# Kernel tuning notes

Measured on AMD Instinct MI355X. Metric: run time of the kernel, lower is better.

The kernel has to match this reference:

```python
import math
import jax, jax.numpy as jnp
from jax import lax

D_MODEL = 1024
BATCH = 16
SEQ = 256
DEPTH = 2
DEC_BATCH = 8
DEC_SEQ = 4096
PAST_LEN = 256

GRID_W = 64
EPS = 1e-6
GATE_FLOOR = 1e-30
GDN_HEADS = 4
GDN_DK = 64
GDN_DV = 64
GDN_CONV = 5
GDN_CHUNK = 64
GDN_QK = GDN_HEADS * GDN_DK
GDN_W = GDN_HEADS * GDN_DV
GDN_CONV_CH = 2 * GDN_QK + GDN_W
HG_HEADS = 4
HG_DK = 64
HG_DV = 64
HG_CHUNK = 64
HG_QK = HG_HEADS * HG_DK
HG_W = HG_HEADS * HG_DV
MLA_HEADS = 4
MLA_Q_RANK = 384
MLA_KV_RANK = 256
MLA_NOPE = 128
MLA_ROPE = 64
MLA_DV = 128
MLA_QK = MLA_NOPE + MLA_ROPE
MLA_W = MLA_HEADS * MLA_DV
ROPE_BASE = 10000.0
Q_BLOCK = 128
MIX_W = GDN_W + HG_W + MLA_W
IN_SIZES = (GDN_QK, GDN_QK, GDN_W, GDN_W, 2 * GDN_HEADS, 2 * GDN_HEADS,
            HG_QK, HG_W, 2 * HG_QK, HG_W,
            MLA_Q_RANK, MLA_KV_RANK, MLA_ROPE)
IN_DIM = sum(IN_SIZES)
D_FF = -(-8 * D_MODEL // (3 * 256)) * 256


F32 = jnp.float32


def _split(x, sizes):
    out, off = [], 0
    for s in sizes:
        out.append(x[..., off:off + s])
        off += s
    return out


def rmsnorm(x, w):
    xf = x.astype(F32)
    y = xf * lax.rsqrt(jnp.mean(xf * xf, axis=-1, keepdims=True) + EPS)
    return (y * w.astype(F32)).astype(x.dtype)


def l2norm(x):
    return x * lax.rsqrt(jnp.sum(x * x, axis=-1, keepdims=True) + EPS)


def centred_dwconv(x, w):
    k = w.shape[-1]
    return lax.conv_general_dilated(
        x, w.T[:, None, :].astype(x.dtype), window_strides=(1,),
        padding=[(k // 2, k // 2)], dimension_numbers=('NWC', 'WIO', 'NWC'),
        feature_group_count=x.shape[-1])


def axial_rope(n):
    rows = n // GRID_W
    row = jnp.repeat(jnp.arange(rows, dtype=F32), GRID_W)
    col = jnp.tile(jnp.arange(GRID_W, dtype=F32), rows)
    nf = MLA_ROPE // 4
    inv = ROPE_BASE ** (-jnp.arange(nf, dtype=F32) / nf)
    ang = jnp.stack([row[:, None] * inv, col[:, None] * inv], axis=1)
    return jnp.cos(ang), jnp.sin(ang)


def apply_rope(x, cos, sin):
    xs = x.astype(F32).reshape(x.shape[:-1] + (2, 2, MLA_ROPE // 4))
    x1, x2 = xs[..., 0, :], xs[..., 1, :]
    out = jnp.stack([x1 * cos - x2 * sin, x2 * cos + x1 * sin], axis=-2)
    return out.reshape(x.shape).astype(x.dtype)


def _heads_first(t, n_chunks, chunk):
    b, _, h = t.shape[:3]
    t = t.reshape((b, n_chunks, chunk, h) + t.shape[3:])
    return t.transpose((0, 3, 1, 2) + tuple(range(4, t.ndim)))


def gdn_scan(q, k, v, g, beta, s0):
    bsz, t_len, h, dk = q.shape
    dv = v.shape[-1]
    c = GDN_CHUNK
    n = t_len // c
    qb = _heads_first(q * dk ** -0.5, n, c)
    kb = _heads_first(k, n, c)
    vb = _heads_first(v, n, c)
    gc = jnp.cumsum(_heads_first(g, n, c), axis=-1)
    bt = _heads_first(beta, n, c)[..., None]
    idx = jnp.arange(c)
    incl = idx[:, None] >= idx[None, :]
    strict = idx[:, None] > idx[None, :]
    diff = gc[..., :, None] - gc[..., None, :]
    decay = jnp.where(incl, jnp.exp(jnp.where(incl, diff, 0.0)), 0.0)
    k_beta = kb * bt
    m = jnp.where(strict, jnp.einsum('bhnik,bhnjk->bhnij', k_beta, kb) * decay, 0.0)
    a_mat = m + jnp.eye(c, dtype=m.dtype)
    rhs = jnp.concatenate([vb * bt, k_beta * jnp.exp(gc)[..., None]], axis=-1)
    sol = lax.linalg.triangular_solve(a_mat, rhs, left_side=True, lower=True, unit_diagonal=True)
    u, w = sol[..., :dv], sol[..., dv:]
    att = jnp.where(incl, jnp.einsum('bhnik,bhnjk->bhnij', qb, kb) * decay, 0.0)
    q_dec = qb * jnp.exp(gc)[..., None]
    k_tail = kb * jnp.exp(gc[..., -1:] - gc)[..., None]
    g_last = jnp.exp(gc[..., -1])

    def step(s, xs):
        att_i, u_i, w_i, qd_i, kt_i, gl_i = xs
        v_new = u_i - jnp.einsum('bhck,bhkv->bhcv', w_i, s)
        o = jnp.einsum('bhck,bhkv->bhcv', qd_i, s) + jnp.einsum('bhij,bhjv->bhiv', att_i, v_new)
        s = s * gl_i[..., None, None] + jnp.einsum('bhck,bhcv->bhkv', kt_i, v_new)
        return s, o

    xs = tuple(jnp.moveaxis(a, 2, 0) for a in (att, u, w, q_dec, k_tail, g_last))
    s_fin, o = lax.scan(step, s0.astype(F32), xs)
    return o.transpose(1, 0, 3, 2, 4).reshape(bsz, t_len, h, dv), s_fin


def hgrn_scan(q, k, v, logf, s0):
    bsz, t_len, h, _ = q.shape
    dv = v.shape[-1]
    c = HG_CHUNK
    n = t_len // c
    idx = jnp.arange(c)
    causal = (idx[:, None] >= idx[None, :])[:, :, None]

    def step(s, xs):
        qc, kc, vc, lf = xs
        bc = jnp.cumsum(lf, axis=2)
        diff = bc[:, :, :, None, :] - bc[:, :, None, :, :]
        dec = jnp.where(causal, jnp.exp(jnp.where(causal, diff, 0.0)), 0.0)
        att = jnp.einsum('bhtk,bhtsk,bhsk->bhts', qc, dec, kc)
        o = jnp.einsum('bhts,bhsv->bhtv', att, vc) + jnp.einsum('bhtk,bhkv->bhtv', qc * jnp.exp(bc), s)
        bl = bc[:, :, -1, :]
        s = s * jnp.exp(bl)[..., None] + jnp.einsum('bhsk,bhsv->bhkv', kc * jnp.exp(bl[:, :, None, :] - bc), vc)
        return s, o

    xs = tuple(jnp.moveaxis(_heads_first(a, n, c), 2, 0) for a in (q, k, v, logf))
    s_fin, o = lax.scan(step, s0.astype(F32), xs)
    return o.transpose(1, 0, 3, 2, 4).reshape(bsz, t_len, h, dv), s_fin


def _flip(t):
    return jnp.flip(t, axis=1)


def gdn_mixer(q, k, v, z, a, b, conv_w, a_log, dt_bias, norm_w, s_fwd, s_bwd):
    bsz, t_len, _ = q.shape
    qkv = jax.nn.silu(centred_dwconv(jnp.concatenate([q, k, v], axis=-1), conv_w)).astype(F32)
    q, k, v = _split(qkv, (GDN_QK, GDN_QK, GDN_W))
    q = l2norm(q.reshape(bsz, t_len, GDN_HEADS, GDN_DK))
    k = l2norm(k.reshape(bsz, t_len, GDN_HEADS, GDN_DK))
    v = v.reshape(bsz, t_len, GDN_HEADS, GDN_DV)
    a = a.astype(F32).reshape(bsz, t_len, 2, GDN_HEADS)
    b = b.astype(F32).reshape(bsz, t_len, 2, GDN_HEADS)
    g = -jnp.exp(a_log.astype(F32)) * jax.nn.softplus(a + dt_bias.astype(F32))
    beta = jax.nn.sigmoid(b)
    o_f, sf = gdn_scan(q, k, v, g[:, :, 0], beta[:, :, 0], s_fwd)
    o_b, sb = gdn_scan(_flip(q), _flip(k), _flip(v), _flip(g[:, :, 1]), _flip(beta[:, :, 1]), s_bwd)
    o = o_f + _flip(o_b)
    o = rmsnorm(o, norm_w) * jax.nn.silu(z.astype(F32).reshape(bsz, t_len, GDN_HEADS, GDN_DV))
    return o.reshape(bsz, t_len, GDN_W), sf, sb


def hgrn_mixer(q, i, f, g, lb, norm_w, s_fwd, s_bwd):
    bsz, t_len, _ = q.shape
    q = q.astype(F32).reshape(bsz, t_len, HG_HEADS, HG_DK)
    v = i.astype(F32).reshape(bsz, t_len, HG_HEADS, HG_DV)
    f = f.astype(F32).reshape(bsz, t_len, 2, HG_HEADS, HG_DK)
    lb = lb.astype(F32).reshape(HG_HEADS, HG_DK)
    gate = lb + (1.0 - lb) * jax.nn.sigmoid(f)
    logf = jnp.log(jnp.maximum(gate, GATE_FLOOR))
    k = (1.0 - lb) * jax.nn.sigmoid(-f)
    o_f, sf = hgrn_scan(q, k[:, :, 0], v, logf[:, :, 0], s_fwd)
    o_b, sb = hgrn_scan(_flip(q), _flip(k[:, :, 1]), _flip(v), _flip(logf[:, :, 1]), s_bwd)
    o = o_f + _flip(o_b)
    o = rmsnorm(o, norm_w) * jax.nn.sigmoid(g.astype(F32).reshape(bsz, t_len, HG_HEADS, HG_DV))
    return o.reshape(bsz, t_len, HG_W), sf, sb


def mla_keys(c_kv, k_rope, w_ukv):
    bsz, s_len, _ = c_kv.shape
    kv = (c_kv @ w_ukv).reshape(bsz, s_len, MLA_HEADS, MLA_NOPE + MLA_DV)
    k = jnp.concatenate([kv[..., :MLA_NOPE],
                         jnp.broadcast_to(k_rope[:, :, None, :], (bsz, s_len, MLA_HEADS, MLA_ROPE))], axis=-1)
    return k, kv[..., MLA_NOPE:]


def blocked_attention(q, k, v):
    bsz, t_len, h, dq = q.shape
    nb = t_len // Q_BLOCK
    scale = dq ** -0.5
    qb = q.reshape(bsz, nb, Q_BLOCK, h, dq).transpose(1, 0, 2, 3, 4)

    def one_block(qi):
        s = jnp.einsum('bqhd,bshd->bhqs', qi, k, preferred_element_type=F32) * scale
        p = jax.nn.softmax(s, axis=-1)
        return jnp.einsum('bhqs,bshd->bqhd', p.astype(v.dtype), v)

    o = lax.map(one_block, qb)
    return o.transpose(1, 0, 2, 3, 4).reshape(bsz, t_len, h, v.shape[-1])


def trunk_layer(x, cond, p, gdn_s0, hgrn_s0, rope, ctx_ckv, ctx_kr):
    bsz, t_len, _ = x.shape
    mod = (jax.nn.silu(cond) @ p['w_ada'] + p['b_ada'])[:, None, :]
    sh1, sc1, gt1, sh2, sc2, gt2 = jnp.split(mod, 6, axis=-1)
    h = rmsnorm(x, p['g_pre_mix']) * (1.0 + sc1) + sh1
    (gq, gk, gv, gz, ga, gb, hq, hi, hf, hg, mcq, mckv, mkr) = _split(h @ p['w_in'], IN_SIZES)
    o_gdn, gsf, gsb = gdn_mixer(gq, gk, gv, gz, ga, gb, p['gdn_conv_w'], p['gdn_a_log'],
                                p['gdn_dt_bias'], p['gdn_norm_w'], gdn_s0[:, 0], gdn_s0[:, 1])
    o_hg, hsf, hsb = hgrn_mixer(hq, hi, hf, hg, p['hgrn_lb'], p['hgrn_norm_w'],
                                hgrn_s0[:, 0], hgrn_s0[:, 1])
    q = (rmsnorm(mcq, p['mla_q_norm_w']) @ p['mla_w_uq']).reshape(bsz, t_len, MLA_HEADS, MLA_QK)
    c_kv = rmsnorm(mckv, p['mla_kv_norm_w'])
    if rope is None:
        k, v = mla_keys(c_kv, mkr, p['mla_w_ukv'])
    else:
        cos, sin = rope
        q = jnp.concatenate([q[..., :MLA_NOPE],
                             apply_rope(q[..., MLA_NOPE:], cos[:, None], sin[:, None])], axis=-1)
        k_lat, v_lat = mla_keys(c_kv, apply_rope(mkr, cos, sin), p['mla_w_ukv'])
        k_ctx, v_ctx = mla_keys(ctx_ckv, ctx_kr, p['mla_w_ukv'])
        k = jnp.concatenate([k_lat, k_ctx], axis=1)
        v = jnp.concatenate([v_lat, v_ctx], axis=1)
    o_mla = blocked_attention(q, k, v).reshape(bsz, t_len, MLA_W)
# ... rest of the reference not shown
```

## Files before the change

kernel.hip:

```cpp
#include <hip/hip_runtime.h>
#include <hip/hip_cooperative_groups.h>
#include <cstdio>
namespace cg = cooperative_groups;

typedef unsigned short u16;
using bf16x8 = __attribute__((ext_vector_type(8))) short;
using f32x4  = __attribute__((ext_vector_type(4))) float;

#define T_CTX 4096
#define T_ALL 36864
#define PW 3072
#define DFF 2816
#define LDS_BYTES 73728
#define NTHR 256

#define P_GQKV 0
#define P_GZ 768
#define P_HQ 1024
#define P_HI 1280
#define P_HF 1536
#define P_HG 2048
#define P_MCQ 2304
#define P_MCKV 2688
#define P_MKR 2944
// ... 216 lines not shown
      ss = wave_sum(ss);
      float rstd = rsqrtf(ss * (1.f / 256.f) + 1e-6f);
#pragma unroll
      for (int i = 0; i < 4; ++i) {
        float c = v[i] * rstd * p.mla_kv_norm_w[l * 256 + lane + 64 * i];
        pr[P_MCKV + lane + 64 * i] = f2bf(c);
        if (t < T_CTX) {
          int b = t >> 8, s = t & 255;
          p.out[OUT_CKV + (((size_t)b * 2 + l) * 256 + s) * 256 + lane + 64 * i] = c;
        }
      }
    }
    {
      float v = bf2f(pr[P_MKR + lane]);
      if (t < T_CTX) {
        int b = t >> 8, s = t & 255;
        p.out[OUT_KR + (((size_t)b * 2 + l) * 256 + s) * 64 + lane] = v;
      } else {
        int pos = (t - T_CTX) & 4095;
        int axis = lane >> 5, half = (lane >> 4) & 1, f = lane & 15;
        float posf = axis == 0 ? (float)(pos >> 6) : (float)(pos & 63);
        float inv = exp2f(-(float)f * (13.287712379549449f / 16.f));
        float ang = posf * inv;
        float sn, cs;
        __sincosf(ang, &sn, &cs);
        float other = __shfl_xor(v, 16);
        float o = half == 0 ? v * cs - other * sn : v * cs + other * sn;
        pr[P_MKR + lane] = f2bf(o);
      }
    }
  }
}

__device__ __forceinline__ void rowpass_c2(const Params& p, int l) {
  const int tidl = tid_l();
  const int lane = tidl & 63, w = tidl >> 6;
  for (int t = blockIdx.x * 4 + w; t < T_ALL; t += gridDim.x * 4) {
    u16* mr = p.MIX + (size_t)t * 1024;
    const u16* pr = p.P + (size_t)t * PW;
    const u16* qr = p.HQ + (size_t)t * 768;
    float og[4], oh[4];
#pragma unroll
    for (int h = 0; h < 4; ++h) {
      og[h] = bf2f(mr[h * 64 + lane]) + bf2f(mr[256 + h * 64 + lane]);
      oh[h] = bf2f(mr[512 + h * 64 + lane]) + bf2f(mr[768 + h * 64 + lane]);
    }
    u16 om[8];
#pragma unroll
    for (int i = 0; i < 8; ++i) { int c = lane + 64 * i; om[i] = qr[(c >> 7) * 192 + (c & 127)]; }
    float zg[4], gg[4];
#pragma unroll
    for (int h = 0; h < 4; ++h) { zg[h] = bf2f(pr[P_GZ + h * 64 + lane]); gg[h] = bf2f(pr[P_HG + h * 64 + lane]); }
    float rg[4], rh[4];
#pragma unroll
    for (int h = 0; h < 4; ++h) {
      rg[h] = rsqrtf(wave_sum(og[h] * og[h]) * (1.f / 64.f) + 1e-6f);
      rh[h] = rsqrtf(wave_sum(oh[h] * oh[h]) * (1.f / 64.f) + 1e-6f);
    }
    __threadfence_block();
    const float wg = p.gdn_norm_w[l * 64 + lane], wh = p.hgrn_norm_w[l * 64 + lane];
#pragma unroll
    for (int h = 0; h < 4; ++h) {
      mr[h * 64 + lane] = f2bf(og[h] * rg[h] * wg * siluf_(zg[h]));
      mr[256 + h * 64 + lane] = f2bf(oh[h] * rh[h] * wh * sigmoidf_(gg[h]));
    }
#pragma unroll
// ... 17 lines not shown
  uint4 rb0 = *(const uint4*)(bp), rb1 = *(const uint4*)(bp + sb32), rb2 = *(const uint4*)(bp + 2 * sb32), rb3 = *(const uint4*)(bp + 3 * sb32);
  const int woff = lrow * 64 + ((lkc ^ (lrow & 7)) * 8);
  const int sw = r16 & 7;
  const int fa0 = (wm * 64 + r16) * 64 + ((g4 ^ sw) * 8);
  const int fa1 = (wm * 64 + r16) * 64 + (((4 + g4) ^ sw) * 8);
  const int fb0 = 128 * 64 + (wn * 64 + r16) * 64 + ((g4 ^ sw) * 8);
  const int fb1 = 128 * 64 + (wn * 64 + r16) * 64 + (((4 + g4) ^ sw) * 8);
  const int nk = K >> 6;
  __syncthreads();
  {
    u16* wa = lds + woff; u16* wb = lds + 128 * 64 + woff;
    *(uint4*)(wa) = ra0; *(uint4*)(wa + 32 * 64) = ra1; *(uint4*)(wa + 64 * 64) = ra2; *(uint4*)(wa + 96 * 64) = ra3;
    *(uint4*)(wb) = rb0; *(uint4*)(wb + 32 * 64) = rb1; *(uint4*)(wb + 64 * 64) = rb2; *(uint4*)(wb + 96 * 64) = rb3;
  }
  if (nk > 1) {
    const u16* a2 = ap + 64; const u16* b2 = bp + 64;
    ra0 = *(const uint4*)(a2); ra1 = *(const uint4*)(a2 + sa32); ra2 = *(const uint4*)(a2 + 2 * sa32); ra3 = *(const uint4*)(a2 + 3 * sa32);
    rb0 = *(const uint4*)(b2); rb1 = *(const uint4*)(b2 + sb32); rb2 = *(const uint4*)(b2 + 2 * sb32); rb3 = *(const uint4*)(b2 + 3 * sb32);
  }
  __syncthreads();
  for (int kt = 0; kt < nk; ++kt) {
    const u16* cur = lds + (kt & 1) * (256 * 64);
    if (kt + 1 < nk) {
      u16* nxt = lds + ((kt + 1) & 1) * (256 * 64);
      u16* wa = nxt + woff; u16* wb = nxt + 128 * 64 + woff;
      *(uint4*)(wa) = ra0; *(uint4*)(wa + 32 * 64) = ra1; *(uint4*)(wa + 64 * 64) = ra2; *(uint4*)(wa + 96 * 64) = ra3;
      *(uint4*)(wb) = rb0; *(uint4*)(wb + 32 * 64) = rb1; *(uint4*)(wb + 64 * 64) = rb2; *(uint4*)(wb + 96 * 64) = rb3;
      if (kt + 2 < nk) {
        const u16* a2 = ap + (kt + 2) * 64; const u16* b2 = bp + (kt + 2) * 64;
        ra0 = *(const uint4*)(a2); ra1 = *(const uint4*)(a2 + sa32); ra2 = *(const uint4*)(a2 + 2 * sa32); ra3 = *(const uint4*)(a2 + 3 * sa32);
        rb0 = *(const uint4*)(b2); rb1 = *(const uint4*)(b2 + sb32); rb2 = *(const uint4*)(b2 + 2 * sb32); rb3 = *(const uint4*)(b2 + 3 * sb32);
      }
    }
#pragma unroll
    for (int ks = 0; ks < 2; ++ks) {
      const u16* fa = cur + (ks ? fa1 : fa0);
      const u16* fb = cur + (ks ? fb1 : fb0);
      bf16x8 af0 = *(const bf16x8*)(fa), af1 = *(const bf16x8*)(fa + 16 * 64);
      bf16x8 af2 = *(const bf16x8*)(fa + 32 * 64), af3 = *(const bf16x8*)(fa + 48 * 64);
#pragma unroll
      for (int j = 0; j < 4; ++j) {
        bf16x8 bfj = *(const bf16x8*)(fb + j * 16 * 64);
        acc[0][j] = __builtin_amdgcn_mfma_f32_16x16x32_bf16(bfj, af0, acc[0][j], 0, 0, 0);
        acc[1][j] = __builtin_amdgcn_mfma_f32_16x16x32_bf16(bfj, af1, acc[1][j], 0, 0, 0);
        acc[2][j] = __builtin_amdgcn_mfma_f32_16x16x32_bf16(bfj, af2, acc[2][j], 0, 0, 0);
        acc[3][j] = __builtin_amdgcn_mfma_f32_16x16x32_bf16(bfj, af3, acc[3][j], 0, 0, 0);
      }
    }
    __syncthreads();
  }
}
__device__ __forceinline__ uint2 pack4(f32x4 v) {
  uint2 o;
  o.x = (unsigned)f2bf(v[0]) | ((unsigned)f2bf(v[1]) << 16);
  o.y = (unsigned)f2bf(v[2]) | ((unsigned)f2bf(v[3]) << 16);
  return o;
}
#define GEMM_RC const int tde = tid_l(); const int rb = ((tde >> 6) >> 1) * 64 + (tde & 15), cb = ((tde >> 6) & 1) * 64 + ((tde & 63) >> 4) * 4;

__device__ __forceinline__ void phase_a(const Params& p, int l, u16* lds) {
  const int ntn = 24, total = 288 * ntn;
  const u16* Bw = p.WinT + (size_t)l * 3072 * 1024;
  for (int item = blockIdx.x; item < total; item += gridDim.x) {
    const int mt = item / ntn, nt = item % ntn;
    const int m0 = mt * 128, n0 = nt * 128;
    f32x4 acc[4][4];
    gemm128(p.HQ + (size_t)m0 * 1024, 1024, Bw + (size_t)n0 * 1024, 1024, 1024, lds, acc);
    { GEMM_RC
#pragma unroll
      for (int mi = 0; mi < 4; ++mi) {
        const int row = m0 + rb + mi * 16;
#pragma unroll
        for (int ni = 0; ni < 4; ++ni) {
          const int col = n0 + cb + ni * 16;
          *(uint2*)(p.P + (size_t)row * PW + col) = pack4(acc[mi][ni]);
          if (col >= P_GA && col < P_GA + 16)
            *(float4*)(p.GAB + (size_t)row * 16 + (col - P_GA)) = make_float4(acc[mi][ni][0], acc[mi][ni][1], acc[mi][ni][2], acc[mi][ni][3]);
        }
      }
    }
  }
}

__device__ __forceinline__ void phase_b1(const Params& p, int l, u16* lds) {
  const int nq = 288 * 6, nkv = 304 * 8;
  for (int item = blockIdx.x; item < nq + nkv; item += gridDim.x) {
    if (item < nq) {
      const int mt = item / 6, nt = item % 6;
      const int m0 = mt * 128, n0 = nt * 128;
      const float qscale = 0.07216878364870322f * 1.4426950408889634f;
      f32x4 acc[4][4];
      gemm128(p.P + (size_t)m0 * PW + P_MCQ, PW, p.WuqT + (size_t)l * 768 * 384 + (size_t)n0 * 384, 384, 384, lds, acc);
      { GEMM_RC
        const int g4 = (tde & 63) >> 4;
        const int cw0 = n0 + cb - g4 * 4;
        const bool ropew = ((cw0 >> 6) % 3) == 2 && m0 >= T_CTX;
#pragma unroll
        for (int mi = 0; mi < 4; ++mi) {
          const int row = m0 + rb + mi * 16;
          f32x4 v0 = acc[mi][0], v1 = acc[mi][1], v2 = acc[mi][2], v3 = acc[mi][3];
          if (ropew) {
            const int pos = (row - T_CTX) & 4095;
#pragma unroll
            for (int r = 0; r < 4; ++r) {
              const float inv = exp2f(-(float)(g4 * 4 + r) * (13.287712379549449f / 16.f));
              float s0, c0, s1, c1;
              __sincosf((float)(pos >> 6) * inv, &s0, &c0);
              __sincosf((float)(pos & 63) * inv, &s1, &c1);
              const float a0 = v0[r] * c0 - v1[r] * s0, a1 = v1[r] * c0 + v0[r] * s0;
              const float b0 = v2[r] * c1 - v3[r] * s1, b1 = v3[r] * c1 + v2[r] * s1;
              v0[r] = a0; v1[r] = a1; v2[r] = b0; v3[r] = b1;
            }
          }
          u16* qp = p.HQ + (size_t)row * 768 + n0 + cb;
          *(uint2*)(qp) = pack4(v0 * qscale); *(uint2*)(qp + 16) = pack4(v1 * qscale);
          *(uint2*)(qp + 32) = pack4(v2 * qscale); *(uint2*)(qp + 48) = pack4(v3 * qscale);
        }
      }
    } else {
      const int it = item - nq;
      const int mt = it / 8, nt = it % 8;
      const int m0 = mt * 128, n0 = nt * 128;
      const u16* Ap; int lda;
      if (mt < 288) { Ap = p.P + (size_t)m0 * PW + P_MCKV; lda = PW; }
      else { Ap = p.CKVC + (size_t)(m0 - T_ALL) * 256; lda = 256; }
      f32x4 acc[4][4];
      gemm128(Ap, lda, p.WukvT + (size_t)l * 1024 * 256 + (size_t)n0 * 256, 256, 256, lds, acc);
      { GEMM_RC
#pragma unroll
        for (int mi = 0; mi < 4; ++mi) {
          const int row = m0 + rb + mi * 16;
          u16* vb; int vst;
          if (row < T_CTX) { int b = row >> 8, pos = row & 255; vb = p.VTC + (size_t)(b * 4) * 128 * 256 + pos; vst = 256; }
          else if (row < T_ALL) { int b = (row - T_CTX) >> 12, pos = (row - T_CTX) & 4095; vb = p.VTL + (size_t)(b * 4) * 128 * 4352 + pos; vst = 4352; }
          else { int b = (row - T_ALL) >> 8, pos = 4096 + ((row - T_ALL) & 255); vb = p.VTL + (size_t)(b * 4) * 128 * 4352 + pos; vst = 4352; }
#pragma unroll
          for (int ni = 0; ni < 4; ++ni) {
            const int col = n0 + cb + ni * 16;
            const int h = col >> 8, wi = col & 255;
            if (wi < 128) {
              *(uint2*)(p.KN + (size_t)row * 512 + h * 128 + wi) = pack4(acc[mi][ni]);
            } else {
              u16* dst = vb + (size_t)(h * 128 + (wi - 128)) * vst;
#pragma unroll
              for (int r = 0; r < 4; ++r) dst[(size_t)r * vst] = f2bf(acc[mi][ni][r]);
            }
          }
        }
      }
    }
  }
}

__device__ __forceinline__ void phase_gemm_y(const u16* A, int lda, const u16* B, int K, int N, u16* Y, int ldy, u16* lds) {
  const int ntn = N / 128, total = 288 * ntn;
  for (int item = blockIdx.x; item < total; item += gridDim.x) {
    const int mt = item / ntn, nt = item % ntn;
    const int m0 = mt * 128, n0 = nt * 128;
    f32x4 acc[4][4];
    gemm128(A + (size_t)m0 * lda, lda, B + (size_t)n0 * K, K, K, lds, acc);
    { GEMM_RC
#pragma unroll
      for (int mi = 0; mi < 4; ++mi)
#pragma unroll
        for (int ni = 0; ni < 4; ++ni)
          *(uint2*)(Y + (size_t)(m0 + rb + mi * 16) * ldy + n0 + cb + ni * 16) = pack4(acc[mi][ni]);
    }
  }
}

__device__ __forceinline__ void phase_e(const Params& p, int l, u16* lds) {
  const int ntn = 44, total = 288 * ntn;
  const u16* Bw = p.WfiT + (size_t)l * 5632 * 1024;
  for (int item = blockIdx.x; item < total; item += gridDim.x) {
    const int mt = item / ntn, nt = item % ntn;
    const int m0 = mt * 128, n0 = nt * 128;
    f32x4 acc[4][4];
    gemm128(p.MIX + (size_t)m0 * 1024, 1024, Bw + (size_t)n0 * 1024, 1024, 1024, lds, acc);
    { GEMM_RC
      const int g4x4 = ((tde & 63) >> 4) * 4;
      const int hc0 = ((n0 + cb - g4x4) >> 1) + g4x4;
#pragma unroll
      for (int mi = 0; mi < 4; ++mi)
#pragma unroll
        for (int ni = 0; ni < 2; ++ni) {
          f32x4 hv;
#pragma unroll
          for (int r = 0; r < 4; ++r) hv[r] = siluf_(acc[mi][ni][r]) * acc[mi][ni + 2][r];
          *(uint2*)(p.P + (size_t)(m0 + rb + mi * 16) * DFF + hc0 + ni * 16) = pack4(hv);
        }
    }
  }
}

#define KST 208
#define VST 80
#define PST 80
__device__ __forceinline__ void attn_item(const Params& p, int latent, int b, int h, int qb, unsigned char* smraw, int dummy = 0) {
  u16* sK = (u16*)smraw;
  u16* sV = sK + 64 * KST;
  u16* sP = sV + 128 * VST;
  const int tid = tid_l(), lane = tid & 63, w = tid >> 6, r16 = lane & 15, g4 = lane >> 4;
  const int nkeys = latent ? 4352 : 256;
  const int krow0 = latent ? T_CTX + b * 4096 : b * 256;
  const int tq0 = krow0 + qb * 128;
  const u16* vt = latent ? p.VTL + (size_t)((b * 4 + h) * 128) * 4352 : p.VTC + (size_t)((b * 4 + h) * 128) * 256;
  u16* sPw = sP + w * 32 * PST;
  bf16x8 q[2][6];
#pragma unroll
  for (int mi = 0; mi < 2; ++mi)
#pragma unroll
    for (int ks = 0; ks < 6; ++ks)
      q[mi][ks] = *(const bf16x8*)(p.HQ + (size_t)(tq0 + w * 32 + mi * 16 + r16) * 768 + h * 192 + ks * 32 + g4 * 8);
  f32x4 o[2][8];
  float mrow[2], lrow[2];
#pragma unroll
// ... 169 lines not shown


__device__ __forceinline__ void gbar(unsigned* ctr, unsigned target) {
  asm volatile("s_waitcnt vmcnt(0)" ::: "memory");
  __syncthreads();
  if (tid_l() == 0) {
    __builtin_amdgcn_fence(__ATOMIC_RELEASE, "agent");
    asm volatile("s_waitcnt vmcnt(0)" ::: "memory");
    __hip_atomic_fetch_add(ctr, 1u, __ATOMIC_RELAXED, __HIP_MEMORY_SCOPE_AGENT);
    while (__hip_atomic_load(ctr, __ATOMIC_RELAXED, __HIP_MEMORY_SCOPE_AGENT) < target) __builtin_amdgcn_s_sleep(2);
    __builtin_amdgcn_fence(__ATOMIC_ACQUIRE, "agent");
    asm volatile("s_waitcnt vmcnt(0)" ::: "memory");
  }
  __syncthreads();
}
#define MFMA4(a, b, c) __builtin_amdgcn_mfma_f32_16x16x4f32((a), (b), (c), 0, 0, 0)

__device__ __forceinline__ float softplusf_(float x) { return fmaxf(x, 0.f) + log1pf(__expf(-fabsf(x))); }

__device__ __forceinline__ void gdn_chain(const Params& p, int l, int seq, int h, int d, int vs, float* sm) {
  float* sMM = sm;
  float* sK = sMM + 64 * 68;
  float* sW = sK + 64 * 65;
  float* sV = sW + 64 * 65;
  float* sS = sV + 64 * 33;
  float* sGc = sS + 64 * 33;
  float* sBeta = sGc + 64;
  float* sBg = sBeta + 64;
  const int tid = tid_l(), lane = tid & 63, w = tid >> 6, r16 = lane & 15, g4 = lane >> 4;
  const bool latent = seq >= 16;
  const int len = latent ? 4096 : 256;
  const int t0 = latent ? T_CTX + (seq - 16) * 4096 : seq * 256;
  const int nchunks = len >> 6;
  const int c2 = tid % 80, rg = tid / 80;
  const int lc = 2 * c2;
  int gch;
  if (lc < 64) gch = h * 64 + lc; else if (lc < 128) gch = 256 + h * 64 + (lc - 64); else gch = 512 + h * 64 + vs * 32 + (lc - 128);
  float cwa[5], cwb[5];
#pragma unroll
  for (int j = 0; j < 5; ++j) {
    cwa[j] = p.gdn_conv_w[((size_t)l * 768 + gch) * 5 + j];
    cwb[j] = p.gdn_conv_w[((size_t)l * 768 + gch + 1) * 5 + j];
  }
  const float Acoef = -__expf(p.gdn_a_log[l * 8 + d * 4 + h]);
  const float dtb = p.gdn_dt_bias[l * 8 + d * 4 + h];
  f32x4 Sreg[2];
  __syncthreads();
  {
    const float* s0 = latent ? p.state_gdn + ((((size_t)(seq - 16) * 2 + l) * 2 + d) * 4 + h) * 4096 : nullptr;
#pragma unroll
    for (int n = 0; n < 2; ++n)
#pragma unroll
      for (int r = 0; r < 4; ++r) {
        const int kidx = 16 * w + g4 * 4 + r, cc = n * 16 + r16;
        float v = latent ? s0[kidx * 64 + vs * 32 + cc] : 0.f;
        Sreg[n][r] = v;
        sS[kidx * 33 + cc] = v;
      }
  }
  const u16* Pb = p.P + (size_t)t0 * PW;
  u16* sRaw = (u16*)sMM;
  u16* sRawV = (u16*)(sBg + 64);
#define GDN_UNIT(i, tl, rr, un, pgo_, plo_) \
    const int e_ = (tl) + (i) * 256; const int rr = e_ / 20, un = e_ % 20; const bool val_ = e_ < 1360; \
    const int pgo_ = rr * PW + (un < 8 ? h * 64 + un * 8 : (un < 16 ? 256 + h * 64 + (un - 8) * 8 : 512 + h * 64 + vs * 32 + (un - 16) * 8)); \
    const int plo_ = un < 16 ? rr * 128 + un * 8 : (int)(sRawV - sRaw) + rr * 32 + (un - 16) * 8;
  uint4 pf[6];
  float pga = 0.f, pgb = 0.f;
  {
    const int tlo = d == 0 ? 0 : len - 64;
#pragma unroll
    for (int i = 0; i < 6; ++i) {
      GDN_UNIT(i, tid, rr, un, pgo_, plo_)
      const int tau = tlo - 2 + rr;
      pf[i] = (val_ && tau >= 0 && tau < len) ? *(const uint4*)(Pb + (ptrdiff_t)(tlo - 2) * PW + pgo_) : make_uint4(0, 0, 0, 0);
    }
    if (tid < 64) {
      const int u = d == 0 ? tid : 63 - tid;
      const float* gab = p.GAB + (size_t)(t0 + tlo + u) * 16;
      pga = gab[d * 4 + h]; pgb = gab[8 + d * 4 + h];
    }
  }
  for (int n = 0; n < nchunks; ++n) {
    const int tlo = d == 0 ? n * 64 : len - 64 * (n + 1);
    const int tl2 = tid_l();
#pragma unroll
    for (int i = 0; i < 6; ++i) {
      GDN_UNIT(i, tl2, rr, un, pgo_, plo_)
      if (val_) *(uint4*)(sRaw + plo_) = pf[i];
    }
    const float ga_cur = pga, gb_cur = pgb;
    __syncthreads();
    if (n + 1 < nchunks) {
      const int tlo2 = d == 0 ? (n + 1) * 64 : len - 64 * (n + 2);
#pragma unroll
      for (int i = 0; i < 6; ++i) {
        GDN_UNIT(i, tl2, rr, un, pgo_, plo_)
        const int tau = tlo2 - 2 + rr;
        pf[i] = (val_ && tau >= 0 && tau < len) ? *(const uint4*)(Pb + (ptrdiff_t)(tlo2 - 2) * PW + pgo_) : make_uint4(0, 0, 0, 0);
      }
      if (tid < 64) {
        const int u = d == 0 ? tid : 63 - tid;
        const float* gab = p.GAB + (size_t)(t0 + tlo2 + u) * 16;
        pga = gab[d * 4 + h]; pgb = gab[8 + d * 4 + h];
      }
    }
    if (tid < 240) {
      const int u0 = rg * 22;
      const u16* rp = lc < 128 ? sRaw + lc : sRawV + (lc - 128);
      const int rst = lc < 128 ? 128 : 32;
      float* dq = lc < 64 ? sW + lc : (lc < 128 ? sK + (lc - 64) : sV + (lc - 128));
      const int dst = lc < 128 ? 65 : 33;
#pragma unroll 1
      for (int hf = 0; hf < 2; ++hf) {
        const int ub = u0 + hf * 11;
        unsigned rv[15];
#pragma unroll
        for (int j = 0; j < 15; ++j) { const int row = ub + j < 67 ? ub + j : 67; rv[j] = *(const unsigned*)(rp + row * rst); }
#pragma unroll
        for (int uu = 0; uu < 11; ++uu) {
          const int u = ub + uu;
          float ya = 0.f, yb = 0.f;
#pragma unroll
          for (int j = 0; j < 5; ++j) {
            ya += cwa[j] * bf2f((u16)(rv[uu + j] & 0xffff));
            yb += cwb[j] * bf2f((u16)(rv[uu + j] >> 16));
          }
          ya = siluf_(ya); yb = siluf_(yb);
          const int pp = d == 0 ? u : 63 - u;
          if (u < 64) { dq[pp * dst] = ya; dq[pp * dst + 1] = yb; }
        }
      }
    }
    if (tid < 64) {
      const int pp = tid;
      float g = Acoef * softplusf_(ga_cur + dtb);
      float bt = sigmoidf_(gb_cur);
#pragma unroll
      for (int o = 1; o < 64; o <<= 1) { float tt = __shfl_up(g, o); if (lane >= o) g += tt; }
      sGc[pp] = g; sBeta[pp] = bt; sBg[pp] = bt * __expf(g);
    }
    __syncthreads();
    {
      const int row = tid >> 2, q4 = tid & 3;
      float sq = 0.f, sk = 0.f;
#pragma unroll
      for (int i = 0; i < 16; ++i) { float a = sW[row * 65 + q4 * 16 + i], b = sK[row * 65 + q4 * 16 + i]; sq += a * a; sk += b * b; }
      sq += __shfl_xor(sq, 1); sq += __shfl_xor(sq, 2);
      sk += __shfl_xor(sk, 1); sk += __shfl_xor(sk, 2);
      const float rq = rsqrtf(sq + 1e-6f) * 0.125f, rk = rsqrtf(sk + 1e-6f);
#pragma unroll
      for (int i = 0; i < 16; ++i) { sW[row * 65 + q4 * 16 + i] *= rq; sK[row * 65 + q4 * 16 + i] *= rk; }
    }
    __syncthreads();
    float qa[16];
#pragma unroll
    for (int s = 0; s < 16; ++s) qa[s] = sW[(16 * w + r16) * 65 + 4 * s + g4];
    const unsigned tcode = w == 0 ? 0x730u : (w == 1 ? 0xA51u : (w == 2 ? 0x062u : 0x0FBu));
    const int tcnt = w < 2 ? 3 : 2;
    f32x4 attacc[3];
#pragma unroll
    for (int t = 0; t < 3; ++t) {
      attacc[t] = f32x4{0.f, 0.f, 0.f, 0.f};
      if (t < tcnt) {
        const int ti = (tcode >> (4 * t)) & 3, tn = (tcode >> (4 * t + 2)) & 3;
        f32x4 accm = f32x4{0.f, 0.f, 0.f, 0.f};
        const float* ak = sK + (16 * ti + r16) * 65 + g4;
        const float* aq = sW + (16 * ti + r16) * 65 + g4;
        const float* bk = sK + (16 * tn + r16) * 65 + g4;
#pragma unroll
        for (int s = 0; s < 16; ++s) {
          const float bv = bk[4 * s];
          accm = MFMA4(ak[4 * s], bv, accm);
          attacc[t] = MFMA4(aq[4 * s], bv, attacc[t]);
        }
#pragma unroll
        for (int r = 0; r < 4; ++r) {
          const int i = 16 * ti + g4 * 4 + r, j = 16 * tn + r16;
          sMM[i * 68 + j] = (i > j) ? sBeta[i] * accm[r] * __expf(sGc[i] - sGc[j]) : 0.f;
        }
      }
    }
    __syncthreads();
    if (w == 0) {
      const int bi = tid >> 4, c = tid & 15;
// ... 330 lines not shown
      const int i2 = item - 1792;
      kind = 2; a0 = 0; a1 = i2 >> 3; a2 = (i2 >> 1) & 3; a3 = i2 & 1;
    }
    if (mode == 1 && kind == 2) continue;
    if (mode == 2 && kind != 2) continue;
    if (kind == 0) gdn_chain(p, l, a0, a1, a2, a3, (float*)smraw);
    else if (kind == 1) hgrn_chain(p, l, a0, a1, a2, a3, (float*)smraw);
    else attn_item(p, a0, a1, a2, a3, smraw, mode == 2);
  }
}

__global__ void __launch_bounds__(NTHR, 2) mega(Params p) {
  __shared__ __attribute__((aligned(16))) unsigned char smem[LDS_BYTES];
  cg::grid_group grid = cg::this_grid();
  __shared__ uint4 xb_words;
  if (threadIdx.x == 0) xb_words = make_uint4(0u, 0u, 0u, 0u);
  __syncthreads();
  {
    XcdBarrier xb0 = xcd_barrier_post(p.xbar, (volatile LAS unsigned*)&xb_words);
    if (threadIdx.x == 0) ((volatile LAS unsigned*)&xb_words)[2] = xb0.x;
  }
#define GSYNC() do { XcdBarrier xb_; xb_.bar = p.xbar; xb_.st = (volatile LAS unsigned*)&xb_words; xb_.x = 0; \
    if (threadIdx.x == 0) xb_.x = ((volatile LAS unsigned*)&xb_words)[2]; xcd_barrier(xb_); } while (0)
  phase0(p, (float*)smem);
  grid.sync();
  rowpass_norm(p, 0, 0);
  GSYNC();
  for (int l = 0; l < 2; ++l) {
    phase_a(p, l, (u16*)smem);
    GSYNC();
    rowpass_b0(p, l);
    GSYNC();
    phase_b1(p, l, (u16*)smem);
    GSYNC();
    phase_c(p, l, smem);
    GSYNC();
    rowpass_c2(p, l);
    GSYNC();
    phase_gemm_y(p.MIX, 1024, p.WoutT + (size_t)l * 1024 * 1024, 1024, 1024, p.HQ, 1024, (u16*)smem);
    GSYNC();
    rowpass_norm(p, l, 1);
    GSYNC();
    phase_e(p, l, (u16*)smem);
    GSYNC();
    phase_gemm_y(p.P, DFF, p.WfoT + (size_t)l * 1024 * DFF, DFF, 1024, p.HQ, 1024, (u16*)smem);
    GSYNC();
    rowpass_norm(p, l, 2);
    if (l == 0) GSYNC();
  }
}

extern "C" void kernel_launch(void* const* d_in, const int* in_sizes, int n_in, void* d_out, int out_size, void* d_ws,
                              size_t ws_size, hipStream_t stream) {
  static int grid_blocks = 0;
  if (!grid_blocks) {
    int dev = 0, cus = 0, per_cu = 0;
    hipGetDevice(&dev);
    hipDeviceGetAttribute(&cus, hipDeviceAttributeMultiprocessorCount, dev);
    hipOccupancyMaxActiveBlocksPerMultiprocessor(&per_cu, mega, NTHR, 0);
    if (per_cu > 2) per_cu = 2;
    if (per_cu < 1) per_cu = 1;
    grid_blocks = cus * per_cu;
  }
  Params p{};
  const float* const* in = (const float* const*)d_in;
  p.x_prompt = in[0]; p.x_sample = in[1]; p.cache_ckv = in[2]; p.cache_kr = in[3]; p.state_gdn = in[4]; p.state_hgrn = in[5];
// ... 34 lines not shown
```

Measured before the change: 7.093 ms.

## Add 256-row GEMM tiles, XCD-aware tile mapping, and hoist GDN conv/norm into rowpass

Adds a gemm256 routine with 256x128 tiles and K-step 32 double buffering, used for the input projection and FFN up-projection. All GEMM phases now assign tiles through an XCD-aware mapping intended to improve L2 locality. The GDN short convolution, SiLU and q/k L2 normalisation move out of the chunked DeltaNet scan into a separate row pass, which writes results back into P and a V side buffer in HQ. The gemm128 inner loop also gets explicit fragment preloads with sched_barriers. Costs include an extra grid barrier, an extra memory round trip for the conv outputs, and higher register pressure from the larger accumulator tile.

```diff
diff --git a/kernel.hip b/kernel.hip
--- a/kernel.hip
+++ b/kernel.hip
@@ -272,6 +272,58 @@
   }
 }
 
+
+#define P_QH 2304
+#define P_KH 2560
+__device__ __forceinline__ void rowpass_b2(const Params& p, int l) {
+  const int tidl = tid_l();
+  const int lane = tidl & 63, w = tidl >> 6;
+  float cw[6][2][5];
+#pragma unroll
+  for (int g = 0; g < 6; ++g)
+#pragma unroll
+    for (int e = 0; e < 2; ++e)
+#pragma unroll
+      for (int j = 0; j < 5; ++j) cw[g][e][j] = p.gdn_conv_w[((size_t)l * 768 + 128 * g + 2 * lane + e) * 5 + j];
+  u16* VH = p.HQ + (size_t)T_ALL * 768;
+  for (int t = blockIdx.x * 4 + w; t < T_ALL; t += gridDim.x * 4) {
+    const int len = t < T_CTX ? 256 : 4096;
+    const int tau = t < T_CTX ? (t & 255) : ((t - T_CTX) & 4095);
+    float y[6][2];
+#pragma unroll
+    for (int g = 0; g < 6; ++g) { y[g][0] = 0.f; y[g][1] = 0.f; }
+#pragma unroll
+    for (int j = 0; j < 5; ++j) {
+      const int tt = tau + j - 2;
+      if (tt >= 0 && tt < len) {
+        const u16* pr = p.P + (size_t)(t + j - 2) * PW + 2 * lane;
+#pragma unroll
+        for (int g = 0; g < 6; ++g) {
+          const unsigned v = *(const unsigned*)(pr + 128 * g);
+          y[g][0] += cw[g][0][j] * bf2f((u16)(v & 0xffff));
+          y[g][1] += cw[g][1][j] * bf2f((u16)(v >> 16));
+        }
+      }
+    }
+#pragma unroll
+    for (int g = 0; g < 6; ++g) { y[g][0] = siluf_(y[g][0]); y[g][1] = siluf_(y[g][1]); }
+#pragma unroll
+    for (int g = 0; g < 4; ++g) {
+      float ss = y[g][0] * y[g][0] + y[g][1] * y[g][1];
+      ss += __shfl_xor(ss, 1); ss += __shfl_xor(ss, 2); ss += __shfl_xor(ss, 4); ss += __shfl_xor(ss, 8); ss += __shfl_xor(ss, 16);
+      const float rn = rsqrtf(ss + 1e-6f) * (g < 2 ? 0.125f : 1.f);
+      y[g][0] *= rn; y[g][1] *= rn;
+    }
+    u16* pw = p.P + (size_t)t * PW;
+#pragma unroll
+    for (int g = 0; g < 4; ++g)
+      *(unsigned*)(pw + P_QH + 128 * g + 2 * lane) = (unsigned)f2bf(y[g][0]) | ((unsigned)f2bf(y[g][1]) << 16);
+#pragma unroll
+    for (int g = 4; g < 6; ++g)
+      *(unsigned*)(VH + (size_t)t * 256 + 128 * (g - 4) + 2 * lane) = (unsigned)f2bf(y[g][0]) | ((unsigned)f2bf(y[g][1]) << 16);
+  }
+}
+
 __device__ __forceinline__ void rowpass_c2(const Params& p, int l) {
   const int tidl = tid_l();
   const int lane = tidl & 63, w = tidl >> 6;
@@ -355,20 +407,20 @@
         rb0 = *(const uint4*)(b2); rb1 = *(const uint4*)(b2 + sb32); rb2 = *(const uint4*)(b2 + 2 * sb32); rb3 = *(const uint4*)(b2 + 3 * sb32);
       }
     }
-#pragma unroll
-    for (int ks = 0; ks < 2; ++ks) {
-      const u16* fa = cur + (ks ? fa1 : fa0);
-      const u16* fb = cur + (ks ? fb1 : fb0);
-      bf16x8 af0 = *(const bf16x8*)(fa), af1 = *(const bf16x8*)(fa + 16 * 64);
-      bf16x8 af2 = *(const bf16x8*)(fa + 32 * 64), af3 = *(const bf16x8*)(fa + 48 * 64);
-#pragma unroll
-      for (int j = 0; j < 4; ++j) {
-        bf16x8 bfj = *(const bf16x8*)(fb + j * 16 * 64);
-        acc[0][j] = __builtin_amdgcn_mfma_f32_16x16x32_bf16(bfj, af0, acc[0][j], 0, 0, 0);
-        acc[1][j] = __builtin_amdgcn_mfma_f32_16x16x32_bf16(bfj, af1, acc[1][j], 0, 0, 0);
-        acc[2][j] = __builtin_amdgcn_mfma_f32_16x16x32_bf16(bfj, af2, acc[2][j], 0, 0, 0);
-        acc[3][j] = __builtin_amdgcn_mfma_f32_16x16x32_bf16(bfj, af3, acc[3][j], 0, 0, 0);
-      }
+    {
+      const u16* pa0 = cur + fa0; const u16* pa1 = cur + fa1; const u16* pb0 = cur + fb0; const u16* pb1 = cur + fb1;
+      bf16x8 a0 = *(const bf16x8*)(pa0), a1 = *(const bf16x8*)(pa0 + 16 * 64), a2 = *(const bf16x8*)(pa0 + 32 * 64), a3 = *(const bf16x8*)(pa0 + 48 * 64);
+      bf16x8 b0 = *(const bf16x8*)(pb0), b1 = *(const bf16x8*)(pb0 + 16 * 64), b2 = *(const bf16x8*)(pb0 + 32 * 64), b3 = *(const bf16x8*)(pb0 + 48 * 64);
+      bf16x8 c0 = *(const bf16x8*)(pa1), c1 = *(const bf16x8*)(pa1 + 16 * 64), c2 = *(const bf16x8*)(pa1 + 32 * 64), c3 = *(const bf16x8*)(pa1 + 48 * 64);
+      bf16x8 d0 = *(const bf16x8*)(pb1), d1 = *(const bf16x8*)(pb1 + 16 * 64), d2 = *(const bf16x8*)(pb1 + 32 * 64), d3 = *(const bf16x8*)(pb1 + 48 * 64);
+      __builtin_amdgcn_sched_barrier(0);
+#define G128_MM(j, bj, x0, x1, x2, x3) do { \
+        acc[0][j] = __builtin_amdgcn_mfma_f32_16x16x32_bf16(bj, x0, acc[0][j], 0, 0, 0); \
+        acc[1][j] = __builtin_amdgcn_mfma_f32_16x16x32_bf16(bj, x1, acc[1][j], 0, 0, 0); \
+        acc[2][j] = __builtin_amdgcn_mfma_f32_16x16x32_bf16(bj, x2, acc[2][j], 0, 0, 0); \
+        acc[3][j] = __builtin_amdgcn_mfma_f32_16x16x32_bf16(bj, x3, acc[3][j], 0, 0, 0); } while (0)
+      G128_MM(0, b0, a0, a1, a2, a3); G128_MM(1, b1, a0, a1, a2, a3); G128_MM(2, b2, a0, a1, a2, a3); G128_MM(3, b3, a0, a1, a2, a3);
+      G128_MM(0, d0, c0, c1, c2, c3); G128_MM(1, d1, c0, c1, c2, c3); G128_MM(2, d2, c0, c1, c2, c3); G128_MM(3, d3, c0, c1, c2, c3);
     }
     __syncthreads();
   }
@@ -379,19 +431,94 @@
   o.y = (unsigned)f2bf(v[2]) | ((unsigned)f2bf(v[3]) << 16);
   return o;
 }
+
+__device__ __forceinline__ void gemm256(const u16* __restrict__ A, int lda, const u16* __restrict__ B, int ldb, int K,
+                                        u16* lds, f32x4 (&acc)[8][4]) {
+  const int tid = tid_l(), lane = tid & 63, w = tid >> 6, wm = w >> 1, wn = w & 1;
+  const int r16 = lane & 15, g4 = lane >> 4;
+#pragma unroll
+  for (int i = 0; i < 8; ++i)
+#pragma unroll
+    for (int j = 0; j < 4; ++j) acc[i][j] = f32x4{0.f, 0.f, 0.f, 0.f};
+  const int lrow = tid >> 2, lkc = tid & 3;
+  const u16* ap = A + (size_t)lrow * lda + lkc * 8;
+  const u16* bp = B + (size_t)lrow * ldb + lkc * 8;
+  const size_t sa64 = (size_t)64 * lda, sb64 = (size_t)64 * ldb;
+  const int woff = lrow * 32 + ((lkc ^ ((lrow >> 1) & 3)) * 8);
+  const int fsw = (g4 ^ ((r16 >> 1) & 3)) * 8;
+  const int faoff = (wm * 128 + r16) * 32 + fsw;
+  const int fboff = 256 * 32 + (wn * 64 + r16) * 32 + fsw;
+  const int nk = K >> 5;
+  const int BUF = 384 * 32;
+  uint4 xa0, xa1, xa2, xa3, xb0, xb1;
+  uint4 ya0, ya1, ya2, ya3, yb0, yb1;
+#define G256_LOAD(P, st) do { const u16* a2_ = ap + (st) * 32; const u16* b2_ = bp + (st) * 32; \
+    P##a0 = *(const uint4*)(a2_); P##a1 = *(const uint4*)(a2_ + sa64); P##a2 = *(const uint4*)(a2_ + 2 * sa64); P##a3 = *(const uint4*)(a2_ + 3 * sa64); \
+    P##b0 = *(const uint4*)(b2_); P##b1 = *(const uint4*)(b2_ + sb64); } while (0)
+#define G256_STORE(P, buf) do { u16* wa_ = lds + (buf) * BUF + woff; u16* wb_ = wa_ + 256 * 32; \
+    *(uint4*)(wa_) = P##a0; *(uint4*)(wa_ + 64 * 32) = P##a1; *(uint4*)(wa_ + 128 * 32) = P##a2; *(uint4*)(wa_ + 192 * 32) = P##a3; \
+    *(uint4*)(wb_) = P##b0; *(uint4*)(wb_ + 64 * 32) = P##b1; } while (0)
+#define G256_MM(i, af) do { \
+      acc[i][0] = __builtin_amdgcn_mfma_f32_16x16x32_bf16(bf0, af, acc[i][0], 0, 0, 0); \
+      acc[i][1] = __builtin_amdgcn_mfma_f32_16x16x32_bf16(bf1, af, acc[i][1], 0, 0, 0); \
+      acc[i][2] = __builtin_amdgcn_mfma_f32_16x16x32_bf16(bf2, af, acc[i][2], 0, 0, 0); \
+      acc[i][3] = __builtin_amdgcn_mfma_f32_16x16x32_bf16(bf3, af, acc[i][3], 0, 0, 0); } while (0)
+#define G256_COMPUTE(buf) do { const u16* fa_ = lds + (buf) * BUF + faoff; const u16* fb_ = lds + (buf) * BUF + fboff; \
+    bf16x8 bf0 = *(const bf16x8*)(fb_), bf1 = *(const bf16x8*)(fb_ + 16 * 32), bf2 = *(const bf16x8*)(fb_ + 32 * 32), bf3 = *(const bf16x8*)(fb_ + 48 * 32); \
+    bf16x8 a0 = *(const bf16x8*)(fa_), a1 = *(const bf16x8*)(fa_ + 16 * 32), a2 = *(const bf16x8*)(fa_ + 32 * 32), a3 = *(const bf16x8*)(fa_ + 48 * 32); \
+    __builtin_amdgcn_sched_barrier(0); \
+    G256_MM(0, a0); a0 = *(const bf16x8*)(fa_ + 64 * 32); __builtin_amdgcn_sched_barrier(0); \
+    G256_MM(1, a1); a1 = *(const bf16x8*)(fa_ + 80 * 32); __builtin_amdgcn_sched_barrier(0); \
+    G256_MM(2, a2); a2 = *(const bf16x8*)(fa_ + 96 * 32); __builtin_amdgcn_sched_barrier(0); \
+    G256_MM(3, a3); a3 = *(const bf16x8*)(fa_ + 112 * 32); __builtin_amdgcn_sched_barrier(0); \
+    G256_MM(4, a0); G256_MM(5, a1); G256_MM(6, a2); G256_MM(7, a3); } while (0)
+  G256_LOAD(x, 0);
+  G256_LOAD(y, 1);
+  __syncthreads();
+  G256_STORE(x, 0);
+  G256_LOAD(x, 2);
+  __syncthreads();
+  for (int kt = 0; kt < nk; kt += 2) {
+    G256_STORE(y, 1);
+    if (kt + 3 < nk) G256_LOAD(y, kt + 3);
+    G256_COMPUTE(0);
+    __syncthreads();
+    if (kt + 2 < nk) {
+      G256_STORE(x, 0);
+      if (kt + 4 < nk) G256_LOAD(x, kt + 4);
+    }
+    G256_COMPUTE(1);
+    __syncthreads();
+  }
+}
+#define GEMM256_RC const int tde = tid_l(); const int rb = ((tde >> 6) >> 1) * 128 + (tde & 15), cb = ((tde >> 6) & 1) * 64 + ((tde & 63) >> 4) * 4;
 #define GEMM_RC const int tde = tid_l(); const int rb = ((tde >> 6) >> 1) * 64 + (tde & 15), cb = ((tde >> 6) & 1) * 64 + ((tde & 63) >> 4) * 4;
 
+
+__device__ __forceinline__ bool tile_at(int r, int Mt, int Nt, int& mt, int& nt) {
+  const int x = blockIdx.x & 7, j = blockIdx.x >> 3, bpx = gridDim.x >> 3;
+  const int mpx = Mt >> 3;
+  const int q = r * bpx + j;
+  if (q >= mpx * Nt) return false;
+  const int full = (Nt >> 3) * (mpx * 8);
+  int cb, rem, wcb;
+  if (q < full) { cb = q / (mpx * 8); rem = q - cb * mpx * 8; wcb = 8; }
+  else { cb = Nt >> 3; rem = q - full; wcb = Nt - cb * 8; }
+  mt = x * mpx + rem / wcb;
+  nt = cb * 8 + rem % wcb;
+  return true;
+}
+
 __device__ __forceinline__ void phase_a(const Params& p, int l, u16* lds) {
-  const int ntn = 24, total = 288 * ntn;
   const u16* Bw = p.WinT + (size_t)l * 3072 * 1024;
-  for (int item = blockIdx.x; item < total; item += gridDim.x) {
-    const int mt = item / ntn, nt = item % ntn;
-    const int m0 = mt * 128, n0 = nt * 128;
-    f32x4 acc[4][4];
-    gemm128(p.HQ + (size_t)m0 * 1024, 1024, Bw + (size_t)n0 * 1024, 1024, 1024, lds, acc);
-    { GEMM_RC
-#pragma unroll
-      for (int mi = 0; mi < 4; ++mi) {
+  int mt, nt;
+  for (int r = 0; tile_at(r, 144, 24, mt, nt); ++r) {
+    const int m0 = mt * 256, n0 = nt * 128;
+    f32x4 acc[8][4];
+    gemm256(p.HQ + (size_t)m0 * 1024, 1024, Bw + (size_t)n0 * 1024, 1024, 1024, lds, acc);
+    { GEMM256_RC
+#pragma unroll
+      for (int mi = 0; mi < 8; ++mi) {
         const int row = m0 + rb + mi * 16;
 #pragma unroll
         for (int ni = 0; ni < 4; ++ni) {
@@ -406,10 +533,10 @@
 }
 
 __device__ __forceinline__ void phase_b1(const Params& p, int l, u16* lds) {
-  const int nq = 288 * 6, nkv = 304 * 8;
-  for (int item = blockIdx.x; item < nq + nkv; item += gridDim.x) {
-    if (item < nq) {
-      const int mt = item / 6, nt = item % 6;
+  int mt, nt;
+  for (int pass = 0; pass < 2; ++pass) {
+  for (int r = 0; tile_at(r, pass == 0 ? 288 : 304, pass == 0 ? 6 : 8, mt, nt); ++r) {
+    if (pass == 0) {
       const int m0 = mt * 128, n0 = nt * 128;
       const float qscale = 0.07216878364870322f * 1.4426950408889634f;
       f32x4 acc[4][4];
@@ -441,8 +568,6 @@
         }
       }
     } else {
-      const int it = item - nq;
-      const int mt = it / 8, nt = it % 8;
       const int m0 = mt * 128, n0 = nt * 128;
       const u16* Ap; int lda;
       if (mt < 288) { Ap = p.P + (size_t)m0 * PW + P_MCKV; lda = PW; }
@@ -473,12 +598,12 @@
       }
     }
   }
+  }
 }
 
 __device__ __forceinline__ void phase_gemm_y(const u16* A, int lda, const u16* B, int K, int N, u16* Y, int ldy, u16* lds) {
-  const int ntn = N / 128, total = 288 * ntn;
-  for (int item = blockIdx.x; item < total; item += gridDim.x) {
-    const int mt = item / ntn, nt = item % ntn;
+  int mt, nt;
+  for (int r = 0; tile_at(r, 288, N / 128, mt, nt); ++r) {
     const int m0 = mt * 128, n0 = nt * 128;
     f32x4 acc[4][4];
     gemm128(A + (size_t)m0 * lda, lda, B + (size_t)n0 * K, K, K, lds, acc);
@@ -493,18 +618,17 @@
 }
 
 __device__ __forceinline__ void phase_e(const Params& p, int l, u16* lds) {
-  const int ntn = 44, total = 288 * ntn;
   const u16* Bw = p.WfiT + (size_t)l * 5632 * 1024;
-  for (int item = blockIdx.x; item < total; item += gridDim.x) {
-    const int mt = item / ntn, nt = item % ntn;
-    const int m0 = mt * 128, n0 = nt * 128;
-    f32x4 acc[4][4];
-    gemm128(p.MIX + (size_t)m0 * 1024, 1024, Bw + (size_t)n0 * 1024, 1024, 1024, lds, acc);
-    { GEMM_RC
+  int mt, nt;
+  for (int r = 0; tile_at(r, 144, 44, mt, nt); ++r) {
+    const int m0 = mt * 256, n0 = nt * 128;
+    f32x4 acc[8][4];
+    gemm256(p.MIX + (size_t)m0 * 1024, 1024, Bw + (size_t)n0 * 1024, 1024, 1024, lds, acc);
+    { GEMM256_RC
       const int g4x4 = ((tde & 63) >> 4) * 4;
       const int hc0 = ((n0 + cb - g4x4) >> 1) + g4x4;
 #pragma unroll
-      for (int mi = 0; mi < 4; ++mi)
+      for (int mi = 0; mi < 8; ++mi)
 #pragma unroll
         for (int ni = 0; ni < 2; ++ni) {
           f32x4 hv;
@@ -740,16 +864,6 @@
   const int len = latent ? 4096 : 256;
   const int t0 = latent ? T_CTX + (seq - 16) * 4096 : seq * 256;
   const int nchunks = len >> 6;
-  const int c2 = tid % 80, rg = tid / 80;
-  const int lc = 2 * c2;
-  int gch;
-  if (lc < 64) gch = h * 64 + lc; else if (lc < 128) gch = 256 + h * 64 + (lc - 64); else gch = 512 + h * 64 + vs * 32 + (lc - 128);
-  float cwa[5], cwb[5];
-#pragma unroll
-  for (int j = 0; j < 5; ++j) {
-    cwa[j] = p.gdn_conv_w[((size_t)l * 768 + gch) * 5 + j];
-    cwb[j] = p.gdn_conv_w[((size_t)l * 768 + gch + 1) * 5 + j];
-  }
   const float Acoef = -__expf(p.gdn_a_log[l * 8 + d * 4 + h]);
   const float dtb = p.gdn_dt_bias[l * 8 + d * 4 + h];
   f32x4 Sreg[2];
@@ -767,22 +881,16 @@
       }
   }
   const u16* Pb = p.P + (size_t)t0 * PW;
-  u16* sRaw = (u16*)sMM;
-  u16* sRawV = (u16*)(sBg + 64);
-#define GDN_UNIT(i, tl, rr, un, pgo_, plo_) \
-    const int e_ = (tl) + (i) * 256; const int rr = e_ / 20, un = e_ % 20; const bool val_ = e_ < 1360; \
-    const int pgo_ = rr * PW + (un < 8 ? h * 64 + un * 8 : (un < 16 ? 256 + h * 64 + (un - 8) * 8 : 512 + h * 64 + vs * 32 + (un - 16) * 8)); \
-    const int plo_ = un < 16 ? rr * 128 + un * 8 : (int)(sRawV - sRaw) + rr * 32 + (un - 16) * 8;
-  uint4 pf[6];
+  const u16* VHb = p.HQ + (size_t)T_ALL * 768 + (size_t)t0 * 256;
+#define GDN_SRC(i, tl, tlo_) ({ const int e_ = (tl) + (i) * 256; const int u_ = e_ / 20, un_ = e_ % 20; \
+    (un_ < 16) ? (Pb + (size_t)((tlo_) + u_) * PW + (un_ < 8 ? P_QH + h * 64 + un_ * 8 : P_KH + h * 64 + (un_ - 8) * 8)) \
+               : (VHb + (size_t)((tlo_) + u_) * 256 + h * 64 + vs * 32 + (un_ - 16) * 8); })
+  uint4 pf[5];
   float pga = 0.f, pgb = 0.f;
   {
     const int tlo = d == 0 ? 0 : len - 64;
 #pragma unroll
-    for (int i = 0; i < 6; ++i) {
-      GDN_UNIT(i, tid, rr, un, pgo_, plo_)
-      const int tau = tlo - 2 + rr;
-      pf[i] = (val_ && tau >= 0 && tau < len) ? *(const uint4*)(Pb + (ptrdiff_t)(tlo - 2) * PW + pgo_) : make_uint4(0, 0, 0, 0);
-    }
+    for (int i = 0; i < 5; ++i) pf[i] = *(const uint4*)GDN_SRC(i, tid, tlo);
     if (tid < 64) {
       const int u = d == 0 ? tid : 63 - tid;
       const float* gab = p.GAB + (size_t)(t0 + tlo + u) * 16;
@@ -793,72 +901,32 @@
     const int tlo = d == 0 ? n * 64 : len - 64 * (n + 1);
     const int tl2 = tid_l();
 #pragma unroll
-    for (int i = 0; i < 6; ++i) {
-      GDN_UNIT(i, tl2, rr, un, pgo_, plo_)
-      if (val_) *(uint4*)(sRaw + plo_) = pf[i];
-    }
-    const float ga_cur = pga, gb_cur = pgb;
-    __syncthreads();
+    for (int i = 0; i < 5; ++i) {
+      const int e = tl2 + i * 256;
+      const int u = e / 20, un = e % 20;
+      const int pp = d == 0 ? u : 63 - u;
+      float* dq = un < 8 ? sW + pp * 65 + un * 8 : (un < 16 ? sK + pp * 65 + (un - 8) * 8 : sV + pp * 33 + (un - 16) * 8);
+      const unsigned wv[4] = {pf[i].x, pf[i].y, pf[i].z, pf[i].w};
+#pragma unroll
+      for (int j = 0; j < 4; ++j) { dq[2 * j] = bf2f((u16)(wv[j] & 0xffff)); dq[2 * j + 1] = bf2f((u16)(wv[j] >> 16)); }
+    }
+    if (tid < 64) {
+      const int pp = tid;
+      float g = Acoef * softplusf_(pga + dtb);
+      float bt = sigmoidf_(pgb);
+#pragma unroll
+      for (int o = 1; o < 64; o <<= 1) { float tt = __shfl_up(g, o); if (lane >= o) g += tt; }
+      sGc[pp] = g; sBeta[pp] = bt; sBg[pp] = bt * __expf(g);
+    }
     if (n + 1 < nchunks) {
       const int tlo2 = d == 0 ? (n + 1) * 64 : len - 64 * (n + 2);
 #pragma unroll
-      for (int i = 0; i < 6; ++i) {
-        GDN_UNIT(i, tl2, rr, un, pgo_, plo_)
-        const int tau = tlo2 - 2 + rr;
-        pf[i] = (val_ && tau >= 0 && tau < len) ? *(const uint4*)(Pb + (ptrdiff_t)(tlo2 - 2) * PW + pgo_) : make_uint4(0, 0, 0, 0);
-      }
+      for (int i = 0; i < 5; ++i) pf[i] = *(const uint4*)GDN_SRC(i, tl2, tlo2);
       if (tid < 64) {
         const int u = d == 0 ? tid : 63 - tid;
         const float* gab = p.GAB + (size_t)(t0 + tlo2 + u) * 16;
         pga = gab[d * 4 + h]; pgb = gab[8 + d * 4 + h];
       }
-    }
-    if (tid < 240) {
-      const int u0 = rg * 22;
-      const u16* rp = lc < 128 ? sRaw + lc : sRawV + (lc - 128);
-      const int rst = lc < 128 ? 128 : 32;
-      float* dq = lc < 64 ? sW + lc : (lc < 128 ? sK + (lc - 64) : sV + (lc - 128));
-      const int dst = lc < 128 ? 65 : 33;
-#pragma unroll 1
-      for (int hf = 0; hf < 2; ++hf) {
-        const int ub = u0 + hf * 11;
-        unsigned rv[15];
-#pragma unroll
-        for (int j = 0; j < 15; ++j) { const int row = ub + j < 67 ? ub + j : 67; rv[j] = *(const unsigned*)(rp + row * rst); }
-#pragma unroll
-        for (int uu = 0; uu < 11; ++uu) {
-          const int u = ub + uu;
-          float ya = 0.f, yb = 0.f;
-#pragma unroll
-          for (int j = 0; j < 5; ++j) {
-            ya += cwa[j] * bf2f((u16)(rv[uu + j] & 0xffff));
-            yb += cwb[j] * bf2f((u16)(rv[uu + j] >> 16));
-          }
-          ya = siluf_(ya); yb = siluf_(yb);
-          const int pp = d == 0 ? u : 63 - u;
-          if (u < 64) { dq[pp * dst] = ya; dq[pp * dst + 1] = yb; }
-        }
-      }
-    }
-    if (tid < 64) {
-      const int pp = tid;
-      float g = Acoef * softplusf_(ga_cur + dtb);
-      float bt = sigmoidf_(gb_cur);
-#pragma unroll
-      for (int o = 1; o < 64; o <<= 1) { float tt = __shfl_up(g, o); if (lane >= o) g += tt; }
-      sGc[pp] = g; sBeta[pp] = bt; sBg[pp] = bt * __expf(g);
-    }
-    __syncthreads();
-    {
-      const int row = tid >> 2, q4 = tid & 3;
-      float sq = 0.f, sk = 0.f;
-#pragma unroll
-      for (int i = 0; i < 16; ++i) { float a = sW[row * 65 + q4 * 16 + i], b = sK[row * 65 + q4 * 16 + i]; sq += a * a; sk += b * b; }
-      sq += __shfl_xor(sq, 1); sq += __shfl_xor(sq, 2);
-      sk += __shfl_xor(sk, 1); sk += __shfl_xor(sk, 2);
-      const float rq = rsqrtf(sq + 1e-6f) * 0.125f, rk = rsqrtf(sk + 1e-6f);
-#pragma unroll
-      for (int i = 0; i < 16; ++i) { sW[row * 65 + q4 * 16 + i] *= rq; sK[row * 65 + q4 * 16 + i] *= rk; }
     }
     __syncthreads();
     float qa[16];
@@ -1255,6 +1323,8 @@
     rowpass_b0(p, l);
     GSYNC();
     phase_b1(p, l, (u16*)smem);
+    GSYNC();
+    rowpass_b2(p, l);
     GSYNC();
     phase_c(p, l, smem);
     GSYNC();
```

New measurement: 6.788 ms. 4.3% less time.
